# Kernel optimization log

Measured on AMD Instinct MI355X. Metric: run time of the kernel, lower is better.

Reference implementation:

```python
import jax, jax.numpy as jnp
from jax import lax
import numpy as np

D_MODEL = 1024
BATCH = 1
SEQ = 16384
DEPTH = 2
DEC_BATCH = 32
DEC_SEQ = 4
PAST_LEN = 16384

N_EVEN = (DEPTH + 1) // 2
N_ODD = DEPTH // 2
ALPHA = (2.0 * DEPTH) ** 0.25
BETA = (8.0 * DEPTH) ** -0.25
LN_EPS = 1e-5

A_WIDTH = D_MODEL // 2
CONV_W = 31

B_WIDTH = D_MODEL // 2
B_HEAD = 64
B_HEADS = B_WIDTH // B_HEAD
DECAY_LORA = 32
A_LORA = 32
LNX_EPS = 64e-5

C_HEAD = 64
C_HEADS = D_MODEL // 128
C_GROUPS = ((128, 1), (512, 4), (2048, 16))
N_G = len(C_GROUPS)
C_GW = C_HEADS * C_HEAD

EVEN_SHIFT = 3 * B_WIDTH + DECAY_LORA + A_LORA
EVEN_COLS = EVEN_SHIFT + 3 * A_WIDTH + B_WIDTH
EVEN_SHIFT_SPLITS = [B_WIDTH, 2 * B_WIDTH, 3 * B_WIDTH, 3 * B_WIDTH + DECAY_LORA]
EVEN_REST_SPLITS = [A_WIDTH, 2 * A_WIDTH, 3 * A_WIDTH]
ODD_COLS = 3 * N_G * C_GW + C_GW
ODD_SPLITS = [N_G * C_GW, 2 * N_G * C_GW, 3 * N_G * C_GW]


def layer_norm(x, g, b, eps=LN_EPS):
    xf = x.astype(jnp.float32)
    mu = xf.mean(-1, keepdims=True)
    var = jnp.square(xf - mu).mean(-1, keepdims=True)
    return ((xf - mu) * lax.rsqrt(var + eps) * g + b).astype(x.dtype)


def wkv_step(S, inp):
    r, w, k, v, kk, a = inp
    sa = jnp.einsum('bhij,bhj->bhi', S, -kk)
    S = S * w[:, :, None, :] + sa[..., :, None] * (kk * a)[..., None, :] + v[..., :, None] * k[..., None, :]
    return S, jnp.einsum('bhij,bhj->bhi', S, r)


def even_mixer(x, conv_buf, shift_prev, wkv, w_in, conv_w, conv_b, cln_g, cln_b, mu, w0, w2, a0, a2,
               k_k, k_a, r_k, lnx_g, lnx_b, w_out):
    Bn, T, _ = x.shape
    f32 = jnp.float32
    p = x @ w_in
    p_sh, p_rest = p[..., :EVEN_SHIFT], p[..., EVEN_SHIFT:]
    p0 = shift_prev.astype(x.dtype) @ w_in[:, :EVEN_SHIFT]
    p_prev = jnp.concatenate([p0[:, None], p_sh[:, :-1]], axis=1)
    p_sh = p_sh + (p_prev - p_sh) * mu
    r, k, v, wd, ad = jnp.split(p_sh, EVEN_SHIFT_SPLITS, axis=-1)
    a_val, a_glu, a_gate, b_gate = jnp.split(p_rest, EVEN_REST_SPLITS, axis=-1)

    u = a_val * jax.nn.sigmoid(a_glu)
    u_ext = jnp.concatenate([conv_buf.astype(u.dtype), u], axis=1)
    c = lax.conv_general_dilated(u_ext, conv_w[:, None, :].astype(u.dtype), window_strides=(1,),
                                 padding='VALID', dimension_numbers=('NWC', 'WIO', 'NWC'),
                                 feature_group_count=A_WIDTH) + conv_b
    new_conv = u_ext[:, -(CONV_W - 1):]
    y_a = jax.nn.silu(layer_norm(c, cln_g, cln_b)) * jax.nn.silu(a_gate)

    heads = lambda z: z.astype(f32).reshape(Bn, T, B_HEADS, B_HEAD)
    w_log = -jax.nn.softplus(-(w0 + jnp.tanh(wd) @ w2).astype(f32)) - 0.5
    decay = jnp.exp(-jnp.exp(w_log))
    a = jax.nn.sigmoid((a0 + ad @ a2).astype(f32))
    kk = heads(k * k_k)
    kk = kk / jnp.maximum(jnp.sqrt(jnp.sum(kk * kk, -1, keepdims=True)), 1e-12)
    k_mod = k.astype(f32) * (1.0 + (a - 1.0) * k_a)
    rh, wh, kh, vh, ah = heads(r), heads(decay), heads(k_mod), heads(v), heads(a)
    xs = tuple(jnp.moveaxis(z, 1, 0) for z in (rh, wh, kh, vh, kk, ah))
    S_final, o = lax.scan(wkv_step, wkv.astype(f32), xs)
    o = jnp.moveaxis(o, 0, 1)
    om = o.mean(-1, keepdims=True)
    ov = jnp.square(o - om).mean(-1, keepdims=True)
    o = ((o - om) * lax.rsqrt(ov + LNX_EPS)).reshape(Bn, T, B_WIDTH) * lnx_g + lnx_b
    bonus = (jnp.sum(rh * kh * r_k, -1, keepdims=True) * vh).reshape(Bn, T, B_WIDTH)
    y_b = ((o + bonus) * jax.nn.silu(b_gate.astype(f32))).astype(x.dtype)

    y = jnp.concatenate([y_a, y_b], axis=-1) @ w_out
    return y, new_conv, x[:, -1], S_final


def band_dilated_attention(q, k, v, window, dil):
    Bn, T, H, hd = q.shape
    span = window // dil
    L = T // dil
    nb = -(-L // span)
    Lp = nb * span

    def classes(z):
        z = z.reshape(Bn, L, dil, H, hd).transpose(0, 2, 1, 3, 4).reshape(Bn * dil, L, H, hd)
        z = jnp.pad(z, ((0, 0), (0, Lp - L), (0, 0), (0, 0)))
        return z.reshape(Bn * dil, nb, span, H, hd)

    def band(z):
        prev = jnp.pad(z[:, :-1], ((0, 0), (1, 0), (0, 0), (0, 0), (0, 0)))
        return jnp.concatenate([prev, z], axis=2)

    qb = classes(q)
    kb, vb = band(classes(k)), band(classes(v))
    s = jnp.einsum('nbqhd,nbkhd->nbhqk', qb, kb).astype(jnp.float32) * (hd ** -0.5)
    qi = np.arange(span)[:, None]
    ki = np.arange(2 * span)[None, :]
    in_band = (ki >= qi) & (ki <= qi + span)
    mask = np.where(np.arange(nb)[:, None, None] == 0, in_band & (ki >= span), in_band)
    s = jnp.where(mask[None, :, None], s, -jnp.inf)
    lse = jax.nn.logsumexp(s, axis=-1)
    pr = jnp.exp(s - lse[..., None])
    o = jnp.einsum('nbhqk,nbkhd->nbqhd', pr, vb.astype(jnp.float32))
    o = o.reshape(Bn, dil, Lp, H, hd)[:, :, :L].transpose(0, 2, 1, 3, 4).reshape(Bn, T, H, hd)
    lse = lse.transpose(0, 1, 3, 2).reshape(Bn, dil, Lp, H)[:, :, :L].transpose(0, 2, 1, 3).reshape(Bn, T, H)
    return o, lse


def gathered_dilated_attention(q, kv_ext, window, dil, n_buf):
    S, hd = q.shape[1], q.shape[-1]
    span = window // dil
    idx = n_buf + np.arange(S)[:, None] - dil * np.arange(span + 1)[None, :]
    valid = idx >= 0
    g = kv_ext[:, np.maximum(idx, 0)]
    s = jnp.einsum('bshd,bsjhd->bshj', q, g[:, :, :, 0]).astype(jnp.float32) * (hd ** -0.5)
    s = jnp.where(valid[None, :, None, :], s, -jnp.inf)
    lse = jax.nn.logsumexp(s, axis=-1)
    pr = jnp.exp(s - lse[..., None])
    o = jnp.einsum('bshj,bsjhd->bshd', pr, g[:, :, :, 1].astype(jnp.float32))
    return o, lse


def odd_mixer(x, bufs, w_in, w_out):
    Bn, T, _ = x.shape
    p = x @ w_in
    q, k, v, gate = jnp.split(p, ODD_SPLITS, axis=-1)
    q = q.reshape(Bn, T, N_G, C_HEADS, C_HEAD)
    k = k.reshape(Bn, T, N_G, C_HEADS, C_HEAD)
    v = v.reshape(Bn, T, N_G, C_HEADS, C_HEAD)
    outs, lses, new = [], [], []
    for gi, (win, dil) in enumerate(C_GROUPS):
        kv = jnp.stack([k[:, :, gi], v[:, :, gi]], axis=2)
        if bufs is None:
            o, lse = band_dilated_attention(q[:, :, gi], k[:, :, gi], v[:, :, gi], win, dil)
            new.append(kv[:, -min(win, T):])
        else:
            buf = bufs[gi].astype(kv.dtype)
            n_buf = buf.shape[1]
            ext = jnp.concatenate([buf, kv], axis=1)
            o, lse = gathered_dilated_attention(q[:, :, gi], ext, win, dil, n_buf)
            new.append(ext[:, -n_buf:])
        outs.append(o)
        lses.append(lse)
    wts = jax.nn.softmax(jnp.stack(lses, 0), axis=0)
    o = jnp.einsum('gbth,gbthd->bthd', wts, jnp.stack(outs, 0))
    y = (o.reshape(Bn, T, C_GW) * jax.nn.silu(gate.astype(jnp.float32))).astype(x.dtype) @ w_out
    return y, new


def setup_inputs(seed: int = 0) -> dict:
    key = jax.random.key(seed)
    ks = iter(jax.random.split(key, 40))
    nrm = lambda shape, scale=1.0: scale * jax.random.normal(next(ks), shape, jnp.float32)
    lb = [min(w, PAST_LEN) for w, _ in C_GROUPS]
    return {
        'x_prompt': nrm((BATCH, SEQ, D_MODEL)),
        'x_sample': nrm((DEC_BATCH, DEC_SEQ, D_MODEL)),
        'state_conv': nrm((N_EVEN, DEC_BATCH, CONV_W - 1, A_WIDTH), 0.5),
        'state_shift': nrm((N_EVEN, DEC_BATCH, D_MODEL)),
        'state_wkv': nrm((N_EVEN, DEC_BATCH, B_HEADS, B_HEAD, B_HEAD), 0.3),
        'cache_kv_w128': nrm((N_ODD, DEC_BATCH, lb[0], 2, C_HEADS, C_HEAD)),
        'cache_kv_w512': nrm((N_ODD, DEC_BATCH, lb[1], 2, C_HEADS, C_HEAD)),
        'cache_kv_w2048': nrm((N_ODD, DEC_BATCH, lb[2], 2, C_HEADS, C_HEAD)),
        'w_in_even': nrm((N_EVEN, D_MODEL, EVEN_COLS), D_MODEL ** -0.5),
        'conv_w': nrm((N_EVEN, CONV_W, A_WIDTH), CONV_W ** -0.5),
        'conv_b': nrm((N_EVEN, A_WIDTH), 0.02),
        'conv_ln_g': 1.0 + nrm((N_EVEN, A_WIDTH), 0.05),
        'conv_ln_b': nrm((N_EVEN, A_WIDTH), 0.02),
        'mu_shift': jax.random.uniform(next(ks), (N_EVEN, EVEN_SHIFT), jnp.float32),
        'w0': jnp.linspace(-6.0, -1.0, B_WIDTH, dtype=jnp.float32) + nrm((N_EVEN, B_WIDTH), 0.1),
        'w2': nrm((N_EVEN, DECAY_LORA, B_WIDTH), 0.1 * DECAY_LORA ** -0.5),
        'a0': nrm((N_EVEN, B_WIDTH), 0.1),
        'a2': nrm((N_EVEN, A_LORA, B_WIDTH), 0.5 * A_LORA ** -0.5),
        'k_k': 0.85 + nrm((N_EVEN, B_WIDTH), 0.05),
        'k_a': 1.0 + nrm((N_EVEN, B_WIDTH), 0.05),
        'r_k': nrm((N_EVEN, B_HEADS, B_HEAD), 0.1),
        'lnx_g': 1.0 + nrm((N_EVEN, B_WIDTH), 0.05),
        'lnx_b': nrm((N_EVEN, B_WIDTH), 0.02),
        'w_out_even': nrm((N_EVEN, A_WIDTH + B_WIDTH, D_MODEL), BETA * (A_WIDTH + B_WIDTH) ** -0.5),
        'w_in_odd': nrm((N_ODD, D_MODEL, ODD_COLS), D_MODEL ** -0.5),
        'w_out_odd': nrm((N_ODD, C_GW, D_MODEL), BETA * C_GW ** -0.5),
        'ln_g': 1.0 + nrm((DEPTH, D_MODEL), 0.05),
        'ln_b': nrm((DEPTH, D_MODEL), 0.02),
    }


def reference(x_prompt, x_sample, state_conv, state_shift, state_wkv, cache_kv_w128, cache_kv_w512,
              cache_kv_w2048, w_in_even, conv_w, conv_b, conv_ln_g, conv_ln_b, mu_shift, w0, w2, a0, a2,
              k_k, k_a, r_k, lnx_g, lnx_b, w_out_even, w_in_odd, w_out_odd, ln_g, ln_b):
    xp, xs = x_prompt, x_sample
    nbp = xp.shape[0]
    caches = (cache_kv_w128, cache_kv_w512, cache_kv_w2048)
    conv_p, conv_s, shift_p, shift_s, wkv_p, wkv_s = [], [], [], [], [], []
    kv_p = [[] for _ in C_GROUPS]
    kv_s = [[] for _ in C_GROUPS]
# ... rest of the reference not shown
```

## Files before the change

### kernel.hip

```cpp
#include <hip/hip_runtime.h>
#include <hip/hip_bf16.h>
#include <hip/hip_cooperative_groups.h>
#include <cstdio>
namespace cg = cooperative_groups;

#ifndef MEGA
#define MEGA 1
#endif
#ifndef REPMASK
#define REPMASK 0
#endif

typedef __attribute__((ext_vector_type(8))) short bf16x8;
typedef __attribute__((ext_vector_type(4))) float f32x4;
typedef unsigned short u16;
#define DEVI __device__ __forceinline__

constexpr int T = 16384;
constexpr int NS = 128;
constexpr int MT = T + NS;
constexpr int MX = MT + 32;
constexpr int MP = 16640;
constexpr int EC = 3648, ECP = 3712, OC = 5120;
constexpr float ALPHA = 1.41421356237f;
// ... 51 lines not shown
DEVI float siluf_(float x) { return x * frcp(1.f + __expf(-x)); }
DEVI int prev_row(int row) {
  if (row < T) return row - 1;
  int q = row - T;
  if (q & 3) return row - 1;
  return MT + (q >> 2);
}

__device__ void transpose_tile(const float* __restrict__ W, u16* __restrict__ Wt, int K, int N, int tk, int tn,
                               float* lds) {
  const int tid = threadIdx.x;
  const int k0 = tk * 64, n0 = tn * 64;
  __syncthreads();
  for (int e = tid; e < 4096; e += 256) {
    int kk = e >> 6, nn = e & 63;
    int n = n0 + nn;
    lds[kk * 65 + nn] = (n < N) ? W[(long)(k0 + kk) * N + n] : 0.f;
  }
  __syncthreads();
  for (int e = tid; e < 4096; e += 256) {
    int nn = e >> 6, kk = e & 63;
    Wt[(long)(n0 + nn) * K + k0 + kk] = f2bf(lds[kk * 65 + nn]);
  }
}

template <int W>
__device__ void copy_cache(const float* __restrict__ src, float* __restrict__ dst, int bid, int nb) {
  constexpr int per_b = (W - 4) * 256;
  constexpr int total = 32 * per_b;
  const f32x4* s4 = (const f32x4*)src;
  f32x4* d4 = (f32x4*)dst;
  const int stride = nb * 256;
  for (int i = bid * 256 + threadIdx.x; i < total; i += 4 * stride) {
    f32x4 v[4];
    int o[4];
#pragma unroll
    for (int k = 0; k < 4; ++k) {
      const int idx = i + k * stride;
      const int ii = min(idx, total - 1);
      const int b = ii / per_b, rem = ii - b * per_b;
      o[k] = idx < total ? b * (W * 256) + rem : -1;
      v[k] = __builtin_nontemporal_load(&s4[b * (W * 256) + rem + 1024]);
    }
#pragma unroll
    for (int k = 0; k < 4; ++k)
      if (o[k] >= 0) __builtin_nontemporal_store(v[k], &d4[o[k]]);
  }
}

__device__ void phaseA(const Params& p, int bid, int nb, char* smem) {
  const int tid = threadIdx.x;
  {
    const long total = (long)MP * 256;
    for (long i = (long)bid * 256 + tid; i < total; i += (long)nb * 256) {
      int row = (int)(i >> 8), c4 = (int)(i & 255);
      float4 v = make_float4(0.f, 0.f, 0.f, 0.f);
      if (row < T) v = ((const float4*)p.x_prompt)[(long)row * 256 + c4];
      else if (row < MT) v = ((const float4*)p.x_sample)[(long)(row - T) * 256 + c4];
      else if (row < MX) v = ((const float4*)p.state_shift)[(long)(row - MT) * 256 + c4];
      ushort4 o;
      o.x = f2bf(v.x); o.y = f2bf(v.y); o.z = f2bf(v.z); o.w = f2bf(v.w);
      ((ushort4*)p.Xb)[i] = o;
    }
  }
  {
    const int n0 = 16 * 58, n1 = n0 + 16 * 16, n2 = n1 + 16 * 80, n3 = n2 + 8 * 16;
    for (int t = bid; t < n3; t += nb) {
      if (t < n0) transpose_tile(p.w_in_even, p.WinE, 1024, EC, t % 16, t / 16, (float*)smem);
      else if (t < n1) transpose_tile(p.w_out_even, p.WoutE, 1024, 1024, (t - n0) % 16, (t - n0) / 16, (float*)smem);
      else if (t < n2) transpose_tile(p.w_in_odd, p.WinO, 1024, OC, (t - n1) % 16, (t - n1) / 16, (float*)smem);
      else transpose_tile(p.w_out_odd, p.WoutO, 512, 1024, (t - n2) % 8, (t - n2) / 8, (float*)smem);
    }
  }
  for (int i = bid * 256 + tid; i < 30 * 512; i += nb * 256) p.U[i - 30 * 512] = 0.f;
  for (int i = bid * 256 + tid; i < 1024 + 32 * 1024; i += nb * 256) {
    if (i < 1024) p.shift_p[i] = p.x_prompt[(long)(T - 1) * 1024 + i];
    else {
      int q = i - 1024, b = q >> 10, c = q & 1023;
      p.shift_s[q] = p.x_sample[(long)(b * 4 + 3) * 1024 + c];
    }
  }
}

DEVI int qs_perm(int t, int g) {
  const int lg = g * 2;
  return t < T ? (t & ((1 << lg) - 1)) * (T >> lg) + (t >> lg) : t;
}
DEVI long qs_off(int sec, int row) { return ((long)sec * MP + row) * 512; }
template <int EPI>
__device__ void gemm_phase(const u16* __restrict__ A, const u16* __restrict__ Bt, int K, int nM, int nN,
                           float* __restrict__ C, int ldc, const float* __restrict__ res0,
                           const float* __restrict__ res1, int bid, int nb, char* smem) {
  u16* sA = (u16*)smem;
  u16* sB = sA + 2 * 5120;
  const int tid = threadIdx.x, lane = tid & 63, w = tid >> 6, wm = w >> 1, wn = w & 1;
  const int lr = lane & 15, lq = lane >> 4;
  const int ntiles = nM * nN, nk = K / 32;
  const int r0 = tid >> 2, kc = tid & 3;
  const int so0 = r0 * 40 + kc * 8, so1 = so0 + 64 * 40;
  for (int tile = bid; tile < ntiles; tile += nb) {
    int nig = 8 * nN, gid = tile / nig, fm = gid * 8, gsz = min(nM - fm, 8);
    int tm = fm + ((tile % nig) % gsz), tn = (tile % nig) / gsz;
    const u16* a0p = A + (long)(tm * 128 + r0) * K + kc * 8;
    const u16* a1p = a0p + 64L * K;
    const u16* b0p = Bt + (long)(tn * 128 + r0) * K + kc * 8;
    const u16* b1p = b0p + 64L * K;
// ... 62 lines not shown
#pragma unroll
          for (int ni = 0; ni < 4; ++ni) cp[ni * 16] = acc[mi][ni][j] + ALPHA * rp[ni * 16];
        } else {
#pragma unroll
          for (int ni = 0; ni < 4; ++ni) cp[ni * 16] = acc[mi][ni][j];
        }
      }
      asm volatile("" ::: "memory");
    }
  }
}

template <int EPI>
__device__ void gemm_big(const u16* __restrict__ A, const u16* __restrict__ Bt, int K, int nM, int nN,
                         float* __restrict__ C, int ldc, int bid, int nb, char* smem) {
  u16* sA = (u16*)smem;
  u16* sB = sA + 2 * 10240;
  const int tid = threadIdx.x, lane = tid & 63, w = tid >> 6, wm = w >> 1, wn = w & 1;
  const int lr = lane & 15, lq = lane >> 4;
  const int ntiles = nM * nN, nk = K / 32;
  const int r0 = tid >> 2, kc = tid & 3;
  const int so = r0 * 40 + kc * 8;
  for (int tile = bid; tile < ntiles; tile += nb) {
    int nig = 8 * nN, gid = tile / nig, fm = gid * 8, gsz = min(nM - fm, 8);
    int tm = fm + ((tile % nig) % gsz), tn = (tile % nig) / gsz;
    const u16* ap = A + (long)(tm * 256 + r0) * K + kc * 8;
    const u16* bp = Bt + (long)(tn * 128 + r0) * K + kc * 8;
    uint4 ra0 = *(const uint4*)ap, ra1 = *(const uint4*)(ap + 64L * K), ra2 = *(const uint4*)(ap + 128L * K),
          ra3 = *(const uint4*)(ap + 192L * K);
    uint4 rb0 = *(const uint4*)bp, rb1 = *(const uint4*)(bp + 64L * K);
    f32x4 acc[8][4];
#pragma unroll
    for (int mi = 0; mi < 8; ++mi)
#pragma unroll
      for (int ni = 0; ni < 4; ++ni) acc[mi][ni] = (f32x4){0.f, 0.f, 0.f, 0.f};
    __syncthreads();
    *(uint4*)&sA[so] = ra0; *(uint4*)&sA[so + 2560] = ra1; *(uint4*)&sA[so + 5120] = ra2; *(uint4*)&sA[so + 7680] = ra3;
    *(uint4*)&sB[so] = rb0; *(uint4*)&sB[so + 2560] = rb1;
    __syncthreads();
    for (int kt = 0; kt < nk; ++kt) {
      const int buf = kt & 1;
      {
        const int kn = min(kt + 1, nk - 1) * 32;
        ra0 = *(const uint4*)(ap + kn); ra1 = *(const uint4*)(ap + 64L * K + kn);
        ra2 = *(const uint4*)(ap + 128L * K + kn); ra3 = *(const uint4*)(ap + 192L * K + kn);
        rb0 = *(const uint4*)(bp + kn); rb1 = *(const uint4*)(bp + 64L * K + kn);
      }
      __builtin_amdgcn_sched_barrier(0);
      const u16* cA = sA + buf * 10240;
      const u16* cB = sB + buf * 5120;
      bf16x8 bfr[4];
#pragma unroll
      for (int ni = 0; ni < 4; ++ni) bfr[ni] = *(const bf16x8*)&cB[(wn * 64 + ni * 16 + lr) * 40 + lq * 8];
#pragma unroll
      for (int mi = 0; mi < 8; ++mi) {
        const bf16x8 af = *(const bf16x8*)&cA[(wm * 128 + mi * 16 + lr) * 40 + lq * 8];
#pragma unroll
        for (int ni = 0; ni < 4; ++ni)
          acc[mi][ni] = __builtin_amdgcn_mfma_f32_16x16x32_bf16(af, bfr[ni], acc[mi][ni], 0, 0, 0);
      }
      __builtin_amdgcn_sched_barrier(0);
      {
        u16* nA = sA + (buf ^ 1) * 10240;
        u16* nB = sB + (buf ^ 1) * 5120;
        *(uint4*)&nA[so] = ra0; *(uint4*)&nA[so + 2560] = ra1; *(uint4*)&nA[so + 5120] = ra2; *(uint4*)&nA[so + 7680] = ra3;
        *(uint4*)&nB[so] = rb0; *(uint4*)&nB[so + 2560] = rb1;
      }
      __syncthreads();
    }
#pragma unroll
    for (int mi = 0; mi < 8; ++mi) {
#pragma unroll
      for (int j = 0; j < 4; ++j) {
        const int row = tm * 256 + wm * 128 + mi * 16 + lq * 4 + j;
        const int col = tn * 128 + wn * 64 + lr;
        if (EPI == 2) {
          const int sec = tn >> 2;
          const int orow = sec < 9 ? qs_perm(row, sec % 3) : row;
          u16* cb = (u16*)C + qs_off(sec, orow) + (tn & 3) * 128 + wn * 64 + lr;
          const float sc = (tn * 128 < 1536) ? 0.125f : 1.f;
#pragma unroll
          for (int ni = 0; ni < 4; ++ni) cb[ni * 16] = f2bf(acc[mi][ni][j] * sc);
        } else {
          float* cp = C + (long)row * ldc + col;
#pragma unroll
          for (int ni = 0; ni < 4; ++ni) cp[ni * 16] = acc[mi][ni][j];
        }
      }
      asm volatile("" ::: "memory");
    }
  }
}

__device__ void phaseC(const Params& p, int bid, int nb, char* smem) {
  float* lwd = (float*)smem;
  float* lad = lwd + 256;
  const int tid = threadIdx.x;
  const float* __restrict__ P = p.P;
#pragma unroll 1
  for (int half = 0; half < 2; ++half) {
    const int c = tid + half * 256;
    float w2c[32], a2c[32];
#pragma unroll
    for (int l = 0; l < 32; ++l) { w2c[l] = p.w2[l * 512 + c]; a2c[l] = p.a2[l * 512 + c]; }
    const float w0c = p.w0[c], a0c = p.a0[c];
    const float mur = p.mu[c], muk = p.mu[512 + c], muv = p.mu[1024 + c];
    const float kkc = p.k_k[c], kac = p.k_a[c];
    const float mwa = p.mu[1536 + (tid & 63)];
    for (int it = bid; it < MT / 8; it += nb) {
      const int row0 = it * 8;
      __syncthreads();
#pragma unroll
      for (int e = tid; e < 512; e += 256) {
// ... 54 lines not shown
  x += dppf<0x141>(x);
  x += dppf<0x4E>(x);
  x += dppf<0xB1>(x);
  return x;
}
template <int R, bool P1>
__device__ void scan_chunk(const Params& p, int h, int row0, int nsteps, const float* __restrict__ init,
                           float* __restrict__ fin0, float* __restrict__ fin1, char* smem) {
  constexpr bool OUT = !P1;
  float* buf = (float*)smem;
  const int tid = threadIdx.x, lane = tid & 63, w = tid >> 6, cg = lane & 7, rg = lane >> 3;
  const int rowb = w * 8 * R + rg * R, j0 = cg * 8;
  const bool isG = P1 && (rowb >= 64);
  const int ib = rowb & 63;
  f2 S[R][4];
#pragma unroll
  for (int rr = 0; rr < R; ++rr) {
    if (!P1) {
      float4 t0 = *(const float4*)(init + (ib + rr) * 64 + j0), t1 = *(const float4*)(init + (ib + rr) * 64 + j0 + 4);
      S[rr][0] = (f2){t0.x, t0.y}; S[rr][1] = (f2){t0.z, t0.w};
      S[rr][2] = (f2){t1.x, t1.y}; S[rr][3] = (f2){t1.z, t1.w};
    } else {
      int d = isG ? ib + rr - j0 : -1;
#pragma unroll
      for (int q = 0; q < 4; ++q) S[rr][q] = (f2){d == 2 * q ? 1.f : 0.f, d == 2 * q + 1 ? 1.f : 0.f};
    }
  }
  const int nch = (nsteps + 15) >> 4;
  const float* __restrict__ sc = p.scan;
  float4 pre[6];
  __syncthreads();
#pragma unroll
  for (int q = 0; q < 6; ++q) {
    int e = tid + q * 256, st = e / 96, rem = e - st * 96, a = rem >> 4, f4 = rem & 15;
    pre[q] = make_float4(0.f, 0.f, 0.f, 0.f);
    if (st < nsteps) pre[q] = *(const float4*)(sc + (long)(row0 + st) * 3072 + a * 512 + h * 64 + f4 * 4);
  }
#pragma unroll
  for (int q = 0; q < 6; ++q) *(float4*)(buf + (tid + q * 256) * 4) = pre[q];
  __syncthreads();
  for (int c = 0; c < nch; ++c) {
    const int s0 = c * 16;
    const int n = min(16, nsteps - s0);
    if (c + 1 < nch) {
#pragma unroll
      for (int q = 0; q < 6; ++q) {
        int e = tid + q * 256, st = e / 96, rem = e - st * 96, a = rem >> 4, f4 = rem & 15;
        int gs = s0 + 16 + st;
        pre[q] = make_float4(0.f, 0.f, 0.f, 0.f);
        if (gs < nsteps) pre[q] = *(const float4*)(sc + (long)(row0 + gs) * 3072 + a * 512 + h * 64 + f4 * 4);
      }
    }
    const float* cb = buf + (c & 1) * 6144;
    for (int s = 0; s < n; ++s) {
      const float* L = cb + s * 384;
      f2 kv[4], kkv[4], nbv[4], rv[4];
      {
        const float4 a = *(const float4*)(L + 128 + j0), b = *(const float4*)(L + 128 + j0 + 4);
        kv[0] = (f2){a.x, a.y}; kv[1] = (f2){a.z, a.w}; kv[2] = (f2){b.x, b.y}; kv[3] = (f2){b.z, b.w};
      }
      {
        const float4 a = *(const float4*)(L + 256 + j0), b = *(const float4*)(L + 256 + j0 + 4);
        kkv[0] = (f2){a.x, a.y}; kkv[1] = (f2){a.z, a.w}; kkv[2] = (f2){b.x, b.y}; kkv[3] = (f2){b.z, b.w};
      }
      {
        const float4 a = *(const float4*)(L + 320 + j0), b = *(const float4*)(L + 320 + j0 + 4);
        nbv[0] = (f2){a.x, a.y}; nbv[1] = (f2){a.z, a.w}; nbv[2] = (f2){b.x, b.y}; nbv[3] = (f2){b.z, b.w};
      }
      if (OUT) {
        const float4 a = *(const float4*)(L + j0), b = *(const float4*)(L + j0 + 4);
        rv[0] = (f2){a.x, a.y}; rv[1] = (f2){a.z, a.w}; rv[2] = (f2){b.x, b.y}; rv[3] = (f2){b.z, b.w};
      }
      float vi[R];
      if (R == 4) {
        const float4 t = *(const float4*)(L + 192 + ib);
        vi[0] = t.x; vi[1] = t.y; vi[2] = t.z; vi[R - 1] = t.w;
      } else {
        const float2 t = *(const float2*)(L + 192 + ib);
        vi[0] = t.x; vi[1] = t.y;
      }
      float o[R], sum[R];
      f2 t[R];
#pragma unroll
      for (int rr = 0; rr < R; ++rr) t[rr] = S[rr][0] * kkv[0];
#pragma unroll
      for (int rr = 0; rr < R; ++rr) t[rr] = __builtin_elementwise_fma(S[rr][1], kkv[1], t[rr]);
#pragma unroll
      for (int rr = 0; rr < R; ++rr) t[rr] = __builtin_elementwise_fma(S[rr][2], kkv[2], t[rr]);
#pragma unroll
      for (int rr = 0; rr < R; ++rr) t[rr] = __builtin_elementwise_fma(S[rr][3], kkv[3], t[rr]);
#pragma unroll
      for (int rr = 0; rr < R; ++rr) sum[rr] = t[rr].x + t[rr].y;
#pragma unroll
      for (int rr = 0; rr < R; ++rr) sum[rr] += dppf<0x141>(sum[rr]);
#pragma unroll
      for (int rr = 0; rr < R; ++rr) sum[rr] += dppf<0x4E>(sum[rr]);
#pragma unroll
      for (int rr = 0; rr < R; ++rr) sum[rr] += dppf<0xB1>(sum[rr]);
      if (isG) {
#pragma unroll
        for (int q = 0; q < 4; ++q)
#pragma unroll
          for (int rr = 0; rr < R; ++rr) S[rr][q] = __builtin_elementwise_fma(nbv[q], (f2){sum[rr], sum[rr]}, S[rr][q]);
      } else {
#pragma unroll
        for (int q = 0; q < 4; ++q)
// ... 167 lines not shown
  for (int c = 0; c < 8; ++c) {
    const int ch = c * 64 + lane;
    const float lg = p.cln_g[ch], lb = p.cln_b[ch];
    const float y0 = (cbuf[(c * 4 + 0) * 64 + lane] - m0) * r0 * lg + lb, y1 = (cbuf[(c * 4 + 1) * 64 + lane] - m1) * r1 * lg + lb,
                y2 = (cbuf[(c * 4 + 2) * 64 + lane] - m2) * r2 * lg + lb, y3 = (cbuf[(c * 4 + 3) * 64 + lane] - m3) * r3 * lg + lb;
    const float g0 = p.P[(long)(row0 + 0) * ECP + 2624 + ch], g1 = p.P[(long)(row0 + 1) * ECP + 2624 + ch],
                g2 = p.P[(long)(row0 + 2) * ECP + 2624 + ch], g3 = p.P[(long)(row0 + 3) * ECP + 2624 + ch];
    p.Y[(long)(row0 + 0) * 1024 + ch] = f2bf(siluf_(y0) * siluf_(g0));
    p.Y[(long)(row0 + 1) * 1024 + ch] = f2bf(siluf_(y1) * siluf_(g1));
    p.Y[(long)(row0 + 2) * 1024 + ch] = f2bf(siluf_(y2) * siluf_(g2));
    p.Y[(long)(row0 + 3) * 1024 + ch] = f2bf(siluf_(y3) * siluf_(g3));
  }
}

__device__ void phaseD1(const Params& p, int bid, int nb, char* smem) {
  for (int it = bid; it < 8 * NCH; it += nb) {
    const int h = it / NCH, c = it - h * NCH;
    scan_chunk<4, true>(p, h, c * CH, CH, nullptr, p.Hbuf + (long)it * 4096, p.Gbuf + (long)it * 4096, smem);
  }
  for (int it = bid; it < 256; it += nb) {
    const int b = it >> 3, h = it & 7;
    scan_chunk<2, false>(p, h, T + b * 4, 4, p.state_wkv + (long)it * 4096, p.wkv_s + (long)it * 4096, nullptr, smem);
  }
  __syncthreads();
  for (int g = bid * 4 + (threadIdx.x >> 6); g < MT / 4; g += nb * 4) conv_wave_item(p, g, (float*)smem + (threadIdx.x >> 6) * 2048);
}
__device__ void phaseD2(const Params& p, int bid, int nb, char* smem) {
  if (bid < 64) { scan_pass2(p, bid, smem); return; }
  copy_cache<128>(p.cache0, p.kvs0, bid - 64, nb - 64);
  copy_cache<512>(p.cache1, p.kvs1, bid - 64, nb - 64);
  copy_cache<2048>(p.cache2, p.kvs2, bid - 64, nb - 64);
}
__device__ void phaseD3(const Params& p, int bid, int nb, char* smem) {
  for (int it = bid; it < 8 * NCH; it += nb) {
    const int h = it / NCH, c = it - h * NCH;
    scan_chunk<2, false>(p, h, c * CH, CH, p.Sst + (long)it * 4096, nullptr, nullptr, smem);
  }
}

__device__ void conv_state_out(const Params& p, int bid, int nb) {
  for (int i = bid * 256 + threadIdx.x; i < 15360 + 491520; i += nb * 256) {
    if (i < 15360) p.conv_p[i] = p.U[(long)(T - 30) * 512 + i];
    else {
      int q = i - 15360, b = q / 15360, rem = q - b * 15360, r = rem >> 9, ch = rem & 511;
      p.conv_s[q] = r < 26 ? p.state_conv[(long)(b * 30 + r + 4) * 512 + ch] : p.U[(long)(T + b * 4 + r - 26) * 512 + ch];
    }
  }
}

__device__ void ln_phase(const float* __restrict__ Z, const float* res0, const float* res1,
                         const float* __restrict__ g, const float* __restrict__ bta,
                         float* out0, float* out1, u16* outb, int bid, int nb) {
  const int lane = threadIdx.x & 63, w = threadIdx.x >> 6;
  for (int row = bid * 4 + w; row < MT; row += nb * 4) {
    const float4* z4 = (const float4*)(Z + (long)row * 1024);
    float4 v[4];
    float s = 0.f;
    const float4* r4 =(const float4*)(row < T ? res0 + (long)row * 1024 : res1 + (long)(row - T) * 1024);
#pragma unroll
    for (int i = 0; i < 4; ++i) {
      float4 z = z4[lane + i * 64], r = r4[lane + i * 64];
      v[i].x = z.x + ALPHA * r.x; v[i].y = z.y + ALPHA * r.y; v[i].z = z.z + ALPHA * r.z; v[i].w = z.w + ALPHA * r.w;
      s += v[i].x + v[i].y + v[i].z + v[i].w;
    }
    float mean = wave_sum(s) * (1.f / 1024.f);
    float q = 0.f;
#pragma unroll
    for (int i = 0; i < 4; ++i) {
      float a = v[i].x - mean, b = v[i].y - mean, c = v[i].z - mean, d = v[i].w - mean;
      q += a * a + b * b + c * c + d * d;
    }
    float rstd = rsqrtf(wave_sum(q) * (1.f / 1024.f) + 1e-5f);
    float* op = row < T ? out0 + (long)row * 1024 : out1 + (long)(row - T) * 1024;
#pragma unroll
    for (int i = 0; i < 4; ++i) {
      float4 gg = ((const float4*)g)[lane + i * 64], bb = ((const float4*)bta)[lane + i * 64];
      float4 o;
      o.x = (v[i].x - mean) * rstd * gg.x + bb.x;
      o.y = (v[i].y - mean) * rstd * gg.y + bb.y;
      o.z = (v[i].z - mean) * rstd * gg.z + bb.z;
      o.w = (v[i].w - mean) * rstd * gg.w + bb.w;
      ((float4*)op)[lane + i * 64] = o;
      if (outb) {
        ushort4 ob;
        ob.x = f2bf(o.x); ob.y = f2bf(o.y); ob.z = f2bf(o.z); ob.w = f2bf(o.w);
        ((ushort4*)(outb + (long)row * 1024))[lane + i * 64] = ob;
      }
    }
  }
}

DEVI float bf2f(u16 v) { return __uint_as_float((unsigned)v << 16); }
struct AttnItem { int g, dil, h, c, l0, qoff; long rbase; };
DEVI AttnItem attn_decode(int item) {
  AttnItem a;
  a.g = item >> 11;
  const int rem = item & 2047;
  a.dil = a.g == 0 ? 1 : (a.g == 1 ? 4 : 16);
  const int nlb = (T / a.dil) >> 6;
  a.h = rem & 7;
  const int cl = rem >> 3;
  a.c = cl / nlb;
  a.l0 = (cl - a.c * nlb) * 64;
  a.qoff = a.g * 512 + a.h * 64;
  a.rbase = (long)a.c * (T / a.dil);
  return a;
// ... 33 lines not shown
DEVI unsigned pk_hi(unsigned a, unsigned b) { return (a >> 16) | (b & 0xffff0000u); }
DEVI void attn_store_v(u16* sVt, const uint4 (&rv)[8]) {
  const int tid = threadIdx.x;
#pragma unroll
  for (int i = 0; i < 2; ++i) {
    const int task = tid + i * 256, kq = task >> 3, dq = task & 7;
    if (task < 416) {
      const uint4 v0 = rv[i * 4], v1 = rv[i * 4 + 1], v2 = rv[i * 4 + 2], v3 = rv[i * 4 + 3];
      u16* base = sVt + (dq * 8) * 208 + kq * 4;
      *(uint2*)(base + 0 * 208) = make_uint2(pk_lo(v0.x, v1.x), pk_lo(v2.x, v3.x));
      *(uint2*)(base + 1 * 208) = make_uint2(pk_hi(v0.x, v1.x), pk_hi(v2.x, v3.x));
      *(uint2*)(base + 2 * 208) = make_uint2(pk_lo(v0.y, v1.y), pk_lo(v2.y, v3.y));
      *(uint2*)(base + 3 * 208) = make_uint2(pk_hi(v0.y, v1.y), pk_hi(v2.y, v3.y));
      *(uint2*)(base + 4 * 208) = make_uint2(pk_lo(v0.z, v1.z), pk_lo(v2.z, v3.z));
      *(uint2*)(base + 5 * 208) = make_uint2(pk_hi(v0.z, v1.z), pk_hi(v2.z, v3.z));
      *(uint2*)(base + 6 * 208) = make_uint2(pk_lo(v0.w, v1.w), pk_lo(v2.w, v3.w));
      *(uint2*)(base + 7 * 208) = make_uint2(pk_hi(v0.w, v1.w), pk_hi(v2.w, v3.w));
    }
  }
}

__device__ void attn_prompt_phase(const Params& p, int bid, int nb, char* smem) {
  u16* sQ = (u16*)smem;
  u16* sK = sQ + 64 * 72;
  u16* sVt = sK;
  u16* sP = sK + 192 * 72;
  const int tid = threadIdx.x, lane = tid & 63, w = tid >> 6, lr = lane & 15, lq = lane >> 4;
  uint4 rq0, rq1, rk[6], rv[8];
  { AttnItem a = attn_decode(min(bid, 6143)); attn_load_qk(p, a, rq0, rq1, rk); }
  for (int item = bid; item < 6144; item += nb) {
    const AttnItem a = attn_decode(item);
    __syncthreads();
    *(uint4*)&sQ[(tid >> 3) * 72 + (tid & 7) * 8] = rq0;
    *(uint4*)&sQ[((tid >> 3) + 32) * 72 + (tid & 7) * 8] = rq1;
#pragma unroll
    for (int i = 0; i < 6; ++i) { const int ch = tid + i * 256; *(uint4*)&sK[(ch >> 3) * 72 + (ch & 7) * 8] = rk[i]; }
    __syncthreads();
    attn_load_v(p, a, rv);
    bf16x8 qf[2];
    qf[0] = *(const bf16x8*)&sQ[(w * 16 + lr) * 72 + lq * 8];
    qf[1] = *(const bf16x8*)&sQ[(w * 16 + lr) * 72 + 32 + lq * 8];
    f32x4 s[9];
#pragma unroll
    for (int kt = 0; kt < 9; ++kt) {
      s[kt] = (f32x4){0.f, 0.f, 0.f, 0.f};
#pragma unroll
      for (int ks = 0; ks < 2; ++ks) {
        bf16x8 kf = *(const bf16x8*)&sK[((w + kt) * 16 + lr) * 72 + ks * 32 + lq * 8];
        s[kt] = __builtin_amdgcn_mfma_f32_16x16x32_bf16(qf[ks], kf, s[kt], 0, 0, 0);
      }
    }
    float m[4], sum[4];
#pragma unroll
    for (int j = 0; j < 4; ++j) {
      float mx = -1e30f;
#pragma unroll
      for (int kt = 0; kt < 9; ++kt) {
        int delta = lq * 4 + j + 128 - kt * 16 - lr;
        int lp = a.l0 - 128 + (w + kt) * 16 + lr;
        bool valid = (delta >= 0) && (delta <= 128) && (lp >= 0);
        float v = valid ? s[kt][j] : -1e30f;
        s[kt][j] = v;
        mx = fmaxf(mx, v);
      }
      mx = row16_max(mx);
      float sm = 0.f;
#pragma unroll
      for (int kt = 0; kt < 9; ++kt) {
        float pe = s[kt][j] > -1e29f ? __expf(s[kt][j] - mx) : 0.f;
        s[kt][j] = pe;
        sm += pe;
      }
      m[j] = mx;
      sum[j] = row16_sum(sm);
    }
    u16* wp = sP + w * 16 * 168;
#pragma unroll
    for (int j = 0; j < 4; ++j) {
#pragma unroll
      for (int kt = 0; kt < 9; ++kt) wp[(lq * 4 + j) * 168 + kt * 16 + lr] = f2bf(s[kt][j]);
      wp[(lq * 4 + j) * 168 + 144 + lr] = 0;
    }
    __syncthreads();
    attn_store_v(sVt, rv);
    { AttnItem an = attn_decode(min(item + nb, 6143)); attn_load_qk(p, an, rq0, rq1, rk); }
    __syncthreads();
    f32x4 o[4];
#pragma unroll
    for (int nt = 0; nt < 4; ++nt) o[nt] = (f32x4){0.f, 0.f, 0.f, 0.f};
#pragma unroll
    for (int ks = 0; ks < 5; ++ks) {
      bf16x8 pf = *(const bf16x8*)&wp[lr * 168 + ks * 32 + lq * 8];
#pragma unroll
      for (int nt = 0; nt < 4; ++nt) {
        bf16x8 vf = *(const bf16x8*)&sVt[(nt * 16 + lr) * 208 + w * 16 + ks * 32 + lq * 8];
        o[nt] = __builtin_amdgcn_mfma_f32_16x16x32_bf16(pf, vf, o[nt], 0, 0, 0);
      }
    }
#pragma unroll
    for (int j = 0; j < 4; ++j) {
      long t = (long)(a.l0 + w * 16 + lq * 4 + j) * a.dil + a.c;
      float inv = 1.f / sum[j];
#pragma unroll
      for (int nt = 0; nt < 4; ++nt) p.AO[((long)a.g * MT + t) * 512 + a.h * 64 + nt * 16 + lr] = o[nt][j] * inv;
      if (lr == 0) p.LSE[((long)a.g * MT + t) * 8 + a.h] = m[j] + __logf(sum[j]);
    }
  }
}

DEVI float4 us4_to_f4(ushort4 v) { return make_float4(bf2f(v.x), bf2f(v.y), bf2f(v.z), bf2f(v.w)); }
__device__ void attn_sample_item(const Params& p, int witem, float* sp) {
  const int lane = threadIdx.x & 63, l16 = lane & 15, kq = lane >> 4;
  const int h = witem & 7, g = (witem >> 3) % 3, bs = witem / 24, b = bs >> 2, s = bs & 3;
  const int dil = g == 0 ? 1 : (g == 1 ? 4 : 16);
  const int W = g == 0 ? 128 : (g == 1 ? 512 : 2048);
  const float* cache = g == 0 ? p.cache0 : (g == 1 ? p.cache1 : p.cache2);
  const int row = T + b * 4 + s;
  const float4 q4 = us4_to_f4(*(const ushort4*)(p.QKVG + qs_off(g, row) + h * 64 + l16 * 4));
  const int jstart = g == 0 ? s + 1 : 1;
  for (int j = 0; j < jstart; ++j) {
    const float4 k4 = us4_to_f4(*(const ushort4*)(p.QKVG + qs_off(3 + g, row - dil * j) + h * 64 + l16 * 4));
    const float sc = row16_sum(k4.x * q4.x + k4.y * q4.y + k4.z * q4.z + k4.w * q4.w);
    if (lane == 0) sp[j] = sc;
  }
  const float* cbase = cache + (long)b * W * 1024 + h * 64 + l16 * 4;
#pragma unroll 11
  for (int jj = 0; jj < 33; ++jj) {
    const int j = jstart + jj * 4 + kq, jc = min(j, 128), idx = W + s - dil * jc;
    const float4 k4 = *(const float4*)(cbase + (long)idx * 1024);
    const float sc = row16_sum(k4.x * q4.x + k4.y * q4.y + k4.z * q4.z + k4.w * q4.w);
    if (l16 == 0 && j <= 128) sp[j] = sc;
  }
  __builtin_amdgcn_s_waitcnt(0);
  __builtin_amdgcn_wave_barrier();
  const float a0 = sp[lane], a1 = sp[lane + 64], a2 = lane == 0 ? sp[128] : -1e30f;
  const float mx = wave_max(fmaxf(fmaxf(a0, a1), a2));
  const float e0 = __expf(a0 - mx), e1 = __expf(a1 - mx), e2 = lane == 0 ? __expf(a2 - mx) : 0.f;
  const float sm = wave_sum(e0 + e1 + e2);
  __builtin_amdgcn_wave_barrier();
  sp[lane] = e0; sp[lane + 64] = e1;
  if (lane == 0) sp[128] = e2;
  __builtin_amdgcn_s_waitcnt(0);
  __builtin_amdgcn_wave_barrier();
  float4 acc = make_float4(0.f, 0.f, 0.f, 0.f);
  for (int j = 0; j < jstart; ++j) {
    const float4 v4 = us4_to_f4(*(const ushort4*)(p.QKVG + qs_off(6 + g, row - dil * j) + h * 64 + l16 * 4));
    const float pj = kq == 0 ? sp[j] : 0.f;
    acc.x += pj * v4.x; acc.y += pj * v4.y; acc.z += pj * v4.z; acc.w += pj * v4.w;
  }
#pragma unroll 11
  for (int jj = 0; jj < 33; ++jj) {
    const int j = jstart + jj * 4 + kq, jc = min(j, 128), idx = W + s - dil * jc;
    const float4 v4 = *(const float4*)(cbase + (long)idx * 1024 + 512);
    const float pj = j <= 128 ? sp[jc] : 0.f;
    acc.x += pj * v4.x; acc.y += pj * v4.y; acc.z += pj * v4.z; acc.w += pj * v4.w;
  }
  acc.x += __shfl_xor(acc.x, 16); acc.y += __shfl_xor(acc.y, 16); acc.z += __shfl_xor(acc.z, 16); acc.w += __shfl_xor(acc.w, 16);
  acc.x += __shfl_xor(acc.x, 32); acc.y += __shfl_xor(acc.y, 32); acc.z += __shfl_xor(acc.z, 32); acc.w += __shfl_xor(acc.w, 32);
  const float inv = 1.f / sm;
  if (kq == 0)
    *(float4*)(p.AO + ((long)g * MT + row) * 512 + h * 64 + l16 * 4) = make_float4(acc.x * inv, acc.y * inv, acc.z * inv, acc.w * inv);
  if (lane == 0) p.LSE[((long)g * MT + row) * 8 + h] = mx + __logf(sm);
  __builtin_amdgcn_wave_barrier();
}

__device__ void phaseI(const Params& p, int bid, int nb, char* smem) {
  attn_prompt_phase(p, bid, nb, smem);
  __syncthreads();
  float* sp = (float*)smem + (threadIdx.x >> 6) * 160;
  for (int it = bid * 4 + (threadIdx.x >> 6); it < 3072; it += nb * 4) attn_sample_item(p, it, sp);
}

DEVI float4 bf4_to_f4(uint2 v) {
  return make_float4(__uint_as_float(v.x << 16), __uint_as_float(v.x & 0xffff0000u), __uint_as_float(v.y << 16),
                     __uint_as_float(v.y & 0xffff0000u));
}
__device__ void copy_kv_out(const Params& p, int g, int W, float* kvp, float* kvs, int bid, int nb) {
  const u16* Q = p.QKVG;
  const int np = W * 256;
  const int ns = 32 * 4 * 256;
  for (int i = bid * 256 + threadIdx.x; i < np + ns; i += nb * 256) {
    if (i < np) {
      int r = i >> 8, rem = i & 255, kv = rem >> 7, c4 = rem & 127;
      ((float4*)kvp)[i] = bf4_to_f4(*(const uint2*)(Q + qs_off(3 + kv * 3 + g, qs_perm(T - W + r, g)) + c4 * 4));
    } else {
      int q = i - np, bs = q >> 8, rem = q & 255, kv = rem >> 7, c4 = rem & 127, b = bs >> 2, s = bs & 3;
      ((float4*)kvs)[((long)(b * W + W - 4 + s) * 2 + kv) * 128 + c4] =
          bf4_to_f4(*(const uint2*)(Q + qs_off(3 + kv * 3 + g, T + bs) + c4 * 4));
    }
  }
}

__device__ void phaseI2(const Params& p, int bid, int nb) {
  const int tid = threadIdx.x;
  for (int i = bid * 256 + tid; i < MT * 128; i += nb * 256) {
    int row = i >> 7, c4 = i & 127, h = c4 >> 4;
    float l0 = p.LSE[((long)row) * 8 + h], l1 = p.LSE[((long)MT + row) * 8 + h], l2 = p.LSE[((long)2 * MT + row) * 8 + h];
    float mx = fmaxf(l0, fmaxf(l1, l2));
    float e0 = __expf(l0 - mx), e1 = __expf(l1 - mx), e2 = __expf(l2 - mx);
    float inv = 1.f / (e0 + e1 + e2);
    e0 *= inv; e1 *= inv; e2 *= inv;
    float4 a0 = ((const float4*)p.AO)[(long)row * 128 + c4];
    float4 a1 = ((const float4*)p.AO)[((long)MT + row) * 128 + c4];
    float4 a2 = ((const float4*)p.AO)[((long)2 * MT + row) * 128 + c4];
    float4 gt = bf4_to_f4(*(const uint2*)(p.QKVG + qs_off(9, row) + c4 * 4));
    ushort4 ob;
    ob.x = f2bf((e0 * a0.x + e1 * a1.x + e2 * a2.x) * siluf_(gt.x));
    ob.y = f2bf((e0 * a0.y + e1 * a1.y + e2 * a2.y) * siluf_(gt.y));
    ob.z = f2bf((e0 * a0.z + e1 * a1.z + e2 * a2.z) * siluf_(gt.z));
    ob.w = f2bf((e0 * a0.w + e1 * a1.w + e2 * a2.w) * siluf_(gt.w));
    ((ushort4*)p.O2)[(long)row * 128 + c4] = ob;
  }
  copy_kv_out(p, 0, 128, p.kvp0, p.kvs0, bid, nb);
  copy_kv_out(p, 1, 512, p.kvp1, p.kvs1, bid, nb);
  copy_kv_out(p, 2, 2048, p.kvp2, p.kvs2, bid, nb);
}

#define XB_TMO      128
#define XB_XCNT(j)  (256  + 64 * (j))
#define XB_XSUB(j)  (1280 + 64 * (j))
#define XB_XGEN(j)  (2304 + 64 * (j))
#define XB_TOP      3328
#define XB_TOPGEN   3392
#define XCD_BAR_WORDS 3456
#define XB_SPIN_CAP (1u << 18)
#define LAS __attribute__((address_space(3)))

__device__ __forceinline__ unsigned xb_ld(unsigned* p)              { return __hip_atomic_load(p, __ATOMIC_RELAXED, __HIP_MEMORY_SCOPE_AGENT); }
__device__ __forceinline__ unsigned xb_add(unsigned* p, unsigned v) { return __hip_atomic_fetch_add(p, v, __ATOMIC_RELAXED, __HIP_MEMORY_SCOPE_AGENT); }
__device__ __forceinline__ unsigned xb_xcc_id() { return (unsigned)__builtin_amdgcn_s_getreg((3 << 11) | 20) & 0xFu; }
#define XB_SPIN(cond, bar) do { unsigned _sp = 0; while (cond) { __builtin_amdgcn_s_sleep(1); \
    if ((++_sp & 255u) == 0u) { if (xb_ld(&(bar)[XB_TMO])) break; if (_sp > XB_SPIN_CAP) { atomicAdd(&(bar)[XB_TMO], 1u); break; } } } } while (0)

struct XcdBarrier {
    unsigned* bar; unsigned x;
    volatile LAS unsigned* st;
};

__device__ __forceinline__ XcdBarrier xcd_barrier_post(unsigned* bar, volatile LAS unsigned* st) {
    XcdBarrier b; b.bar = bar; b.x = xb_xcc_id(); b.st = st;
    if (threadIdx.x == 0) (void)xb_add(&bar[XB_XCNT(b.x)], 1u);
    return b;
}
__device__ __forceinline__ void xcd_barrier_complete(unsigned* bar, unsigned x, unsigned& nloc, unsigned& nx) {
    const unsigned G = gridDim.x * gridDim.y * gridDim.z;
    unsigned sum, cnt, mine, sp = 0u;
    for (;;) {
// ... 162 lines not shown
```

Baseline: 1.451 ms.

## Add loop unrolling, preload A fragments with MFMA priority, interleave softmax reductions

Adds unroll pragmas to several grid-stride loops (input conversion, LN, kv copy, merge) and to the WKV scan step loop so more memory operations are in flight. In the GEMM the A fragments are loaded from LDS before the MFMA block, and that block is wrapped in s_setprio. The windowed-attention softmax now interleaves the four row reductions using DPP steps instead of running them serially per row. These raise register pressure and may lower occupancy in the mega kernel.

```diff
diff --git a/kernel.hip b/kernel.hip
--- a/kernel.hip
+++ b/kernel.hip
@@ -127,6 +127,7 @@
   const int tid = threadIdx.x;
   {
     const long total = (long)MP * 256;
+#pragma unroll 4
     for (long i = (long)bid * 256 + tid; i < total; i += (long)nb * 256) {
       int row = (int)(i >> 8), c4 = (int)(i & 255);
       float4 v = make_float4(0.f, 0.f, 0.f, 0.f);
@@ -295,13 +296,17 @@
       bf16x8 bfr[4];
 #pragma unroll
       for (int ni = 0; ni < 4; ++ni) bfr[ni] = *(const bf16x8*)&cB[(wn * 64 + ni * 16 + lr) * 40 + lq * 8];
+      bf16x8 afr[8];
+#pragma unroll
+      for (int mi = 0; mi < 8; ++mi) afr[mi] = *(const bf16x8*)&cA[(wm * 128 + mi * 16 + lr) * 40 + lq * 8];
+      __builtin_amdgcn_s_setprio(1);
 #pragma unroll
       for (int mi = 0; mi < 8; ++mi) {
-        const bf16x8 af = *(const bf16x8*)&cA[(wm * 128 + mi * 16 + lr) * 40 + lq * 8];
 #pragma unroll
         for (int ni = 0; ni < 4; ++ni)
-          acc[mi][ni] = __builtin_amdgcn_mfma_f32_16x16x32_bf16(af, bfr[ni], acc[mi][ni], 0, 0, 0);
-      }
+          acc[mi][ni] = __builtin_amdgcn_mfma_f32_16x16x32_bf16(afr[mi], bfr[ni], acc[mi][ni], 0, 0, 0);
+      }
+      __builtin_amdgcn_s_setprio(0);
       __builtin_amdgcn_sched_barrier(0);
       {
         u16* nA = sA + (buf ^ 1) * 10240;
@@ -462,6 +467,7 @@
       }
     }
     const float* cb = buf + (c & 1) * 6144;
+#pragma unroll 2
     for (int s = 0; s < n; ++s) {
       const float* L = cb + s * 384;
       f2 kv[4], kkv[4], nbv[4], rv[4];
@@ -735,6 +741,7 @@
                          const float* __restrict__ g, const float* __restrict__ bta,
                          float* out0, float* out1, u16* outb, int bid, int nb) {
   const int lane = threadIdx.x & 63, w = threadIdx.x >> 6;
+#pragma unroll 2
   for (int row = bid * 4 + w; row < MT; row += nb * 4) {
     const float4* z4 = (const float4*)(Z + (long)row * 1024);
     float4 v[4];
@@ -874,28 +881,46 @@
     }
     float m[4], sum[4];
 #pragma unroll
-    for (int j = 0; j < 4; ++j) {
-      float mx = -1e30f;
-#pragma unroll
-      for (int kt = 0; kt < 9; ++kt) {
-        int delta = lq * 4 + j + 128 - kt * 16 - lr;
-        int lp = a.l0 - 128 + (w + kt) * 16 + lr;
-        bool valid = (delta >= 0) && (delta <= 128) && (lp >= 0);
-        float v = valid ? s[kt][j] : -1e30f;
+    for (int j = 0; j < 4; ++j) m[j] = -1e30f;
+#pragma unroll
+    for (int kt = 0; kt < 9; ++kt) {
+      const int lp = a.l0 - 128 + (w + kt) * 16 + lr;
+#pragma unroll
+      for (int j = 0; j < 4; ++j) {
+        const int delta = lq * 4 + j + 128 - kt * 16 - lr;
+        const bool valid = (delta >= 0) && (delta <= 128) && (lp >= 0);
+        const float v = valid ? s[kt][j] : -1e30f;
         s[kt][j] = v;
-        mx = fmaxf(mx, v);
-      }
-      mx = row16_max(mx);
-      float sm = 0.f;
-#pragma unroll
-      for (int kt = 0; kt < 9; ++kt) {
-        float pe = s[kt][j] > -1e29f ? __expf(s[kt][j] - mx) : 0.f;
+        m[j] = fmaxf(m[j], v);
+      }
+    }
+#pragma unroll
+    for (int j = 0; j < 4; ++j) m[j] = fmaxf(m[j], dppf<0x128>(m[j]));
+#pragma unroll
+    for (int j = 0; j < 4; ++j) m[j] = fmaxf(m[j], dppf<0x124>(m[j]));
+#pragma unroll
+    for (int j = 0; j < 4; ++j) m[j] = fmaxf(m[j], dppf<0x4E>(m[j]));
+#pragma unroll
+    for (int j = 0; j < 4; ++j) m[j] = fmaxf(m[j], dppf<0xB1>(m[j]));
+#pragma unroll
+    for (int j = 0; j < 4; ++j) sum[j] = 0.f;
+#pragma unroll
+    for (int kt = 0; kt < 9; ++kt) {
+#pragma unroll
+      for (int j = 0; j < 4; ++j) {
+        const float pe = s[kt][j] > -1e29f ? __expf(s[kt][j] - m[j]) : 0.f;
         s[kt][j] = pe;
-        sm += pe;
-      }
-      m[j] = mx;
-      sum[j] = row16_sum(sm);
-    }
+        sum[j] += pe;
+      }
+    }
+#pragma unroll
+    for (int j = 0; j < 4; ++j) sum[j] += dppf<0x128>(sum[j]);
+#pragma unroll
+    for (int j = 0; j < 4; ++j) sum[j] += dppf<0x124>(sum[j]);
+#pragma unroll
+    for (int j = 0; j < 4; ++j) sum[j] += dppf<0x4E>(sum[j]);
+#pragma unroll
+    for (int j = 0; j < 4; ++j) sum[j] += dppf<0xB1>(sum[j]);
     u16* wp = sP + w * 16 * 168;
 #pragma unroll
     for (int j = 0; j < 4; ++j) {
@@ -1001,6 +1026,7 @@
   const u16* Q = p.QKVG;
   const int np = W * 256;
   const int ns = 32 * 4 * 256;
+#pragma unroll 4
   for (int i = bid * 256 + threadIdx.x; i < np + ns; i += nb * 256) {
     if (i < np) {
       int r = i >> 8, rem = i & 255, kv = rem >> 7, c4 = rem & 127;
@@ -1015,6 +1041,7 @@
 
 __device__ void phaseI2(const Params& p, int bid, int nb) {
   const int tid = threadIdx.x;
+#pragma unroll 4
   for (int i = bid * 256 + tid; i < MT * 128; i += nb * 256) {
     int row = i >> 7, c4 = i & 127, h = c4 >> 4;
     float l0 = p.LSE[((long)row) * 8 + h], l1 = p.LSE[((long)MT + row) * 8 + h], l2 = p.LSE[((long)2 * MT + row) * 8 + h];
```

New measurement: 1.425 ms. No clear change (-1.8%).
